# Optimization experiments

Hardware: AMD Instinct MI355X
Metric: run time of the kernel (lower is better)

Reference implementation:

```python
import jax, jax.numpy as jnp
from jax import lax

D_MODEL = 2048
BATCH = 2
SEQ = 4096
DEPTH = 1
DEC_BATCH = 32
DEC_SEQ = 1
PAST_LEN = 16384

HEAD_DIM = 64
N_Q_HEADS = 16
N_KV_HEADS = 4
Q_PER_KV = N_Q_HEADS // N_KV_HEADS
D_ATTN = N_Q_HEADS * HEAD_DIM
D_KV = N_KV_HEADS * HEAD_DIM
WINDOW = 128
ATTN_BLOCK = 128
ROPE_THETA = 10000.0
D_RNN = 1024
N_RNN_BLOCKS = 16
RNN_BLOCK = D_RNN // N_RNN_BLOCKS
CONV_WIDTH = 4
LRU_C = 8.0
D_FF = 5632
N_MOD = 9
EPS = 1e-6
D_IN = D_ATTN + 2 * D_KV + 2 * D_RNN + 2 * D_MODEL
SPLITS = (D_ATTN, D_ATTN + D_KV, D_ATTN + 2 * D_KV, D_ATTN + 2 * D_KV + D_RNN,
          D_ATTN + 2 * D_KV + 2 * D_RNN, D_ATTN + 2 * D_KV + 2 * D_RNN + D_MODEL)


def rmsnorm(x, g):
    xf = x.astype(jnp.float32)
    y = xf * lax.rsqrt(jnp.mean(xf * xf, axis=-1, keepdims=True) + EPS)
    return (y * g.astype(jnp.float32)).astype(x.dtype)


def modulate(x, g, shift, scale):
    return rmsnorm(x, g) * (1 + scale) + shift


def swiglu(x, w1, w3, w2):
    return (jax.nn.silu(x @ w1) * (x @ w3)) @ w2


def rope(x, pos):
    half = HEAD_DIM // 2
    inv = ROPE_THETA ** (-jnp.arange(half, dtype=jnp.float32) * 2.0 / HEAD_DIM)
    ang = pos.astype(jnp.float32)[:, None] * inv[None, :]
    cos = jnp.cos(ang)[:, None, :]
    sin = jnp.sin(ang)[:, None, :]
    xf = x.astype(jnp.float32)
    x1, x2 = xf[..., :half], xf[..., half:]
    return jnp.concatenate([x1 * cos - x2 * sin, x2 * cos + x1 * sin], axis=-1).astype(x.dtype)


def sink_softmax(s, sinks):
    sk = sinks.astype(jnp.float32).reshape(N_KV_HEADS, Q_PER_KV, 1, 1)
    m = jnp.maximum(jnp.max(s, axis=-1, keepdims=True), sk)
    p = jnp.exp(s - m)
    return p / (jnp.sum(p, axis=-1, keepdims=True) + jnp.exp(sk - m))


def window_attn_prompt(q, k, v, sinks):
    B, S = q.shape[0], q.shape[1]
    nb = S // ATTN_BLOCK
    qb = q.reshape(B, nb, ATTN_BLOCK, N_KV_HEADS, Q_PER_KV, HEAD_DIM)
    kb = k.reshape(B, nb, ATTN_BLOCK, N_KV_HEADS, HEAD_DIM)
    vb = v.reshape(B, nb, ATTN_BLOCK, N_KV_HEADS, HEAD_DIM)
    pad = ((0, 0), (1, 0), (0, 0), (0, 0), (0, 0))
    kk = jnp.concatenate([jnp.pad(kb[:, :-1], pad), kb], axis=2)
    vv = jnp.concatenate([jnp.pad(vb[:, :-1], pad), vb], axis=2)
    i = jnp.arange(ATTN_BLOCK)[:, None]
    j = jnp.arange(2 * ATTN_BLOCK)[None, :]
    rel = ATTN_BLOCK + i - j
    band = (rel >= 0) & (rel < WINDOW)
    blk = jnp.arange(nb)[:, None, None]
    mask = band[None] & ((blk > 0) | (j[None] >= ATTN_BLOCK))
    s = jnp.einsum('bnqkgd,bnjkd->bnkgqj', qb, kk).astype(jnp.float32) * (HEAD_DIM ** -0.5)
    s = jnp.where(mask[None, :, None, None], s, -jnp.inf)
    p = sink_softmax(s, sinks).astype(v.dtype)
    o = jnp.einsum('bnkgqj,bnjkd->bnqkgd', p, vv)
    return o.reshape(B, S, D_ATTN)


def window_attn_sample(q, k_new, v_new, k_buf, v_buf, sinks):
    DB, T = q.shape[0], q.shape[1]
    kk = jnp.concatenate([k_buf, k_new], axis=1)
    vv = jnp.concatenate([v_buf, v_new], axis=1)
    nbuf = k_buf.shape[1]
    qpos = PAST_LEN + jnp.arange(T)
    kpos = jnp.concatenate([PAST_LEN - nbuf + jnp.arange(nbuf), PAST_LEN + jnp.arange(T)])
    rel = qpos[:, None] - kpos[None, :]
    mask = (rel >= 0) & (rel < WINDOW)
    qg = q.reshape(DB, T, N_KV_HEADS, Q_PER_KV, HEAD_DIM)
    s = jnp.einsum('btkgd,bjkd->bkgtj', qg, kk).astype(jnp.float32) * (HEAD_DIM ** -0.5)
    s = jnp.where(mask[None, None, None], s, -jnp.inf)
    p = sink_softmax(s, sinks).astype(v_new.dtype)
    o = jnp.einsum('bkgtj,bjkd->btkgd', p, vv)
    return o.reshape(DB, T, D_ATTN)


def causal_conv(x, buf, w, b):
    T = x.shape[1]
    xp = jnp.concatenate([buf, x], axis=1)
    y = b
    for t in range(CONV_WIDTH):
        y = y + xp[:, t:t + T] * w[t]
    return y, xp[:, -(CONV_WIDTH - 1):]


def rglru(x, h0, w_rg, b_rg, w_ig, b_ig, lam):
    B, T, _ = x.shape
    xb = x.reshape(B, T, N_RNN_BLOCKS, RNN_BLOCK)
    r = jax.nn.sigmoid(jnp.einsum('bthi,hij->bthj', xb, w_rg).reshape(B, T, D_RNN) + b_rg)
    ig = jax.nn.sigmoid(jnp.einsum('bthi,hij->bthj', xb, w_ig).reshape(B, T, D_RNN) + b_ig)
    log_a = -LRU_C * r.astype(jnp.float32) * jax.nn.softplus(-lam.astype(jnp.float32))
    a = jnp.exp(log_a)
    u = jnp.sqrt(-jnp.expm1(2.0 * log_a)) * (ig * x).astype(jnp.float32)
    u = u.at[:, 0].add(a[:, 0] * h0.astype(jnp.float32))

    def combine(e, l):
        return e[0] * l[0], l[0] * e[1] + l[1]

    _, h = lax.associative_scan(combine, (a, u), axis=1)
    h = h.astype(x.dtype)
    return h, h[:, -1]


def trunk_layer(x, c, pos, conv_buf, h0, k_buf, v_buf, prompt, p):
    mod = jax.nn.silu(c) @ p['w_ada'] + p['b_ada']
    sh1, sc1, ga1, shm, scm, gam, sh2, sc2, ga2 = jnp.split(mod[:, None, :], N_MOD, axis=-1)
    x = x + 0.5 * ga1 * swiglu(modulate(x, p['g_norm_ffn1'], sh1, sc1), p['ffn1_w1'], p['ffn1_w3'], p['ffn1_w2'])
    h = modulate(x, p['g_norm_mix'], shm, scm)
    z = h @ p['w_in']
    q, k, v, rx, rg, g_att, g_rnn = jnp.split(z, SPLITS, axis=-1)
    B, T = x.shape[0], x.shape[1]
    q = rope(rmsnorm(q.reshape(B, T, N_Q_HEADS, HEAD_DIM), p['g_q']), pos)
    k = rope(rmsnorm(k.reshape(B, T, N_KV_HEADS, HEAD_DIM), p['g_k']), pos)
    v = v.reshape(B, T, N_KV_HEADS, HEAD_DIM)
    if prompt:
        o_att = window_attn_prompt(q, k, v, p['sinks'])
        k_state, v_state = k[:, -WINDOW:], v[:, -WINDOW:]
    else:
        o_att = window_attn_sample(q, k, v, k_buf, v_buf, p['sinks'])
        k_state, v_state = k, v
    xc, conv_state = causal_conv(rx, conv_buf, p['conv_w'], p['conv_b'])
    hr, h_last = rglru(xc, h0, p['w_rg'], p['b_rg'], p['w_ig'], p['b_ig'], p['lru_lambda'])
    o_rnn = hr * jax.nn.gelu(rg)
    mix = jax.nn.sigmoid(g_att) * (o_att @ p['w_pa']) + jax.nn.sigmoid(g_rnn) * (o_rnn @ p['w_pr'])
    x = x + gam * (mix @ p['w_out'])
    x = x + 0.5 * ga2 * swiglu(modulate(x, p['g_norm_ffn2'], sh2, sc2), p['ffn2_w1'], p['ffn2_w3'], p['ffn2_w2'])
    return x, k_state, v_state, h_last, conv_state


def setup_inputs(seed: int = 0) -> dict:
    key = jax.random.key(seed)
    ks = jax.random.split(key, 40)
    f32 = jnp.float32

    def nrm(k, shape, scale):
        return jax.random.normal(k, shape, f32) * scale

    a = jax.random.uniform(ks[30], (DEPTH, D_RNN), f32, minval=0.9, maxval=0.999)
    s = a ** 0.125
    lru_lambda = jnp.log(s) - jnp.log1p(-s)
    return {
        'x_prompt': nrm(ks[0], (BATCH, SEQ, D_MODEL), 1.0),
        'x_sample': nrm(ks[1], (DEC_BATCH, DEC_SEQ, D_MODEL), 1.0),
        'c_prompt': nrm(ks[2], (BATCH, D_MODEL), 1.0),
        'c_sample': nrm(ks[3], (DEC_BATCH, D_MODEL), 1.0),
        'cache_k': nrm(ks[4], (DEPTH, DEC_BATCH, WINDOW, N_KV_HEADS, HEAD_DIM), 1.0),
        'cache_v': nrm(ks[5], (DEPTH, DEC_BATCH, WINDOW, N_KV_HEADS, HEAD_DIM), 1.0),
        'state_h': nrm(ks[6], (DEPTH, DEC_BATCH, D_RNN), 0.5),
        'state_conv': nrm(ks[7], (DEPTH, DEC_BATCH, CONV_WIDTH - 1, D_RNN), 1.0),
        'w_ada': nrm(ks[8], (DEPTH, D_MODEL, N_MOD * D_MODEL), D_MODEL ** -0.5),
        'b_ada': nrm(ks[9], (DEPTH, N_MOD * D_MODEL), 0.02),
        'g_norm_ffn1': 1.0 + nrm(ks[10], (DEPTH, D_MODEL), 0.02),
        'g_norm_mix': 1.0 + nrm(ks[11], (DEPTH, D_MODEL), 0.02),
        'g_norm_ffn2': 1.0 + nrm(ks[12], (DEPTH, D_MODEL), 0.02),
        'ffn1_w1': nrm(ks[13], (DEPTH, D_MODEL, D_FF), D_MODEL ** -0.5),
        'ffn1_w3': nrm(ks[14], (DEPTH, D_MODEL, D_FF), D_MODEL ** -0.5),
        'ffn1_w2': nrm(ks[15], (DEPTH, D_FF, D_MODEL), D_FF ** -0.5),
        'ffn2_w1': nrm(ks[16], (DEPTH, D_MODEL, D_FF), D_MODEL ** -0.5),
        'ffn2_w3': nrm(ks[17], (DEPTH, D_MODEL, D_FF), D_MODEL ** -0.5),
        'ffn2_w2': nrm(ks[18], (DEPTH, D_FF, D_MODEL), D_FF ** -0.5),
        'w_in': nrm(ks[19], (DEPTH, D_MODEL, D_IN), D_MODEL ** -0.5),
        'g_q': 1.0 + nrm(ks[20], (DEPTH, HEAD_DIM), 0.02),
        'g_k': 1.0 + nrm(ks[21], (DEPTH, HEAD_DIM), 0.02),
        'sinks': nrm(ks[22], (DEPTH, N_Q_HEADS), 0.5),
        'conv_w': nrm(ks[23], (DEPTH, CONV_WIDTH, D_RNN), CONV_WIDTH ** -0.5),
        'conv_b': nrm(ks[24], (DEPTH, D_RNN), 0.02),
        'w_rg': nrm(ks[25], (DEPTH, N_RNN_BLOCKS, RNN_BLOCK, RNN_BLOCK), RNN_BLOCK ** -0.5),
        'b_rg': nrm(ks[26], (DEPTH, D_RNN), 0.02),
        'w_ig': nrm(ks[27], (DEPTH, N_RNN_BLOCKS, RNN_BLOCK, RNN_BLOCK), RNN_BLOCK ** -0.5),
        'b_ig': nrm(ks[28], (DEPTH, D_RNN), 0.02),
        'lru_lambda': lru_lambda,
        'w_pa': nrm(ks[31], (DEPTH, D_ATTN, D_MODEL), D_ATTN ** -0.5),
        'w_pr': nrm(ks[32], (DEPTH, D_RNN, D_MODEL), D_RNN ** -0.5),
        'w_out': nrm(ks[33], (DEPTH, D_MODEL, D_MODEL), D_MODEL ** -0.5),
    }
# ... rest of the reference not shown
```

## Files before the change

### kernel.hip

```cpp
#include <hip/hip_runtime.h>
#include <hip/hip_cooperative_groups.h>
#include <cstdio>
#include <cstdint>
#include <cmath>
namespace pg8 {
#define PG8_LAS __attribute__((address_space(3)))
typedef unsigned short bf16_t;
typedef short bf16x8 __attribute__((ext_vector_type(8)));
typedef float f32x4 __attribute__((ext_vector_type(4)));
typedef unsigned u32x4 __attribute__((ext_vector_type(4)));
constexpr int BM = 256, BK = 64, HALF = 128, HTB = HALF * BK * 2  , STAGE_BYTES = 8 * HTB, NXCD = 8, WGM = 8;

__host__ __device__ __forceinline__ int lds_byte(int r, int c) { const int st = (r >> 4) * 2 + (c >> 5), rr = r & 15, cc = c & 31, ob = rr * 64 + cc * 2; return st * 1024 + (ob ^ (((ob >> 9) & 1) << 5)); }
__host__ __device__ __forceinline__ void stage_rc(int b, int& R, int& C) { const int st = b / 1024, sb = b % 1024, swz = sb ^ (((sb >> 9) & 1) << 5); R = (st >> 1) * 16 + swz / 64; C = (st & 1) * 32 + (swz % 64) / 2; }
__host__ __device__ __forceinline__ int perm32(int rho) { const int n = rho >> 4, i = rho & 15; return 8 * (i >> 2) + 4 * n + (i & 3); }

struct Unit { int pm, pn; };
struct Gemm { const bf16_t* A; const bf16_t* Bt; int M, N, K; };

struct StaticOrder {
    int nM, nN, nwg, G, c;
    __host__ __device__ void init(int M, int N, int G_, int c_) { nM = M / BM; nN = N / BM; nwg = nM * nN; G = G_; c = c_; }
    __host__ __device__ bool next(int i, Unit& u) const {
        const long L = (long)i * G + c; if (L >= nwg) return false;
// ... 214 lines not shown
                    for (int n = 0; n < 2; ++n) acc[a][b][m][n] = (f32x4){0.f, 0.f, 0.f, 0.f};
        cur = nxt; cA = nA; cB = nB; ++ui;
        if constexpr (ALIGN_EPI) { if (wr == 1) PG8_BAR; }
    }
    PG8_WAIT_V(0);
    if constexpr (!ALIGN_EPI) { if (wr == 0) PG8_BAR; }
    PG8_BAR;
    if constexpr (Epi::AFTER_DRAIN) { E.fused(acc, cur, wr, wc, fr, fq, lds, wid, lane); S.done(cur); }
#undef PG8_SA
#undef PG8_SB
#undef PG8_STAGE
#undef PG8_LDA
#undef PG8_LDB
#undef PG8_MMA
#undef PG8_WAIT_V
#undef PG8_WAIT_L
#undef PG8_BAR
#undef PG8_SCHED
}
}
namespace cg = cooperative_groups;
#ifndef MK_ONE_LAUNCH
#define MK_ONE_LAUNCH 1
#endif
constexpr int NWAVES = 8, NTHREADS = 512;
constexpr int DM = 2048, SEQ = 4096, MPROMPT = 8192, NSAMP = 32, MROWS = 8224, MPAD = 8448;
constexpr int DFF = 5632, DIN = 7680, DATT = 1024, DRNN = 1024, MODW = 18432, NBROW = 34;
constexpr int ZQ = 0, ZK = 1024, ZV = 1280, ZRX = 1536, ZRG = 2560, ZGA = 3584, ZGR = 5632;
constexpr int NCHUNK = 64, TCHUNK = 64;
constexpr float EPSN = 1e-6f;
constexpr size_t O_Y = 0, O_KP = 16842752, O_VP = 16908288, O_KS = 16973824, O_VS = 16982016, O_HP = 16990208, O_HS = 16992256, O_CP = 17025024, O_CS = 17031168, O_END = 17129472;
constexpr size_t MiB = 1u << 20;
constexpr size_t WS_W13A = 0, WS_W2A = 44 * MiB, WS_W13B = 66 * MiB, WS_W2B = 110 * MiB, WS_WIN = 132 * MiB, WS_WPA = 162 * MiB, WS_WPR = 166 * MiB, WS_WOUT = 170 * MiB;
constexpr size_t WS_XN = 178 * MiB, WS_HZ = 211 * MiB, WS_X = 335 * MiB, WS_OATT = 401 * MiB, WS_ORNN = 418 * MiB, WS_MIX = 435 * MiB, WS_MOD = 468 * MiB, WS_ROPE = 471 * MiB;
constexpr size_t WS_CA = 473 * MiB, WS_CH = WS_CA + 512 * 1024, WS_BAR = 474 * MiB, WS_END = 475 * MiB;
constexpr int MISC_OFF = 147456 - 64;
constexpr int LDS_BYTES = 147456;

#define LAS __attribute__((address_space(3)))
typedef unsigned short bf16;
typedef unsigned v4u __attribute__((ext_vector_type(4)));
typedef unsigned v2u __attribute__((ext_vector_type(2)));
typedef float f32x4 __attribute__((ext_vector_type(4)));
typedef float f32x16 __attribute__((ext_vector_type(16)));
typedef short bf16x8 __attribute__((ext_vector_type(8)));
#define LDS_WAIT() asm volatile("s_waitcnt lgkmcnt(0)" ::: "memory")
#define MFMA32(a, b, c) __builtin_amdgcn_mfma_f32_32x32x16_bf16((a), (b), (c), 0, 0, 0)
#define MFMA16(a, b, c) __builtin_amdgcn_mfma_f32_16x16x32_bf16((a), (b), (c), 0, 0, 0)
__device__ __forceinline__ unsigned pk2(float lo, float hi) { return pg8::cvt_pk_bf16(lo, hi); }
__device__ __forceinline__ float bflo(unsigned w) { return __uint_as_float(w << 16); }
__device__ __forceinline__ float bfhi(unsigned w) { return __uint_as_float(w & 0xffff0000u); }
__device__ __forceinline__ float bf1(bf16 h) { return __uint_as_float((unsigned)h << 16); }
__device__ __forceinline__ float fsig(float x) { return __builtin_amdgcn_rcpf(1.f + __builtin_amdgcn_exp2f(-1.44269504f * x)); }
__device__ __forceinline__ float fexp(float x) { return __builtin_amdgcn_exp2f(1.44269504f * x); }
__device__ __forceinline__ float gelu_tanh(float x) { const float t = 0.7978845608f * (x + 0.044715f * x * x * x); return x * fsig(2.f * t); }
__device__ __forceinline__ bf16x8 pack8(const float (&v)[8]) { v4u p; p.x = pk2(v[0], v[1]); p.y = pk2(v[2], v[3]); p.z = pk2(v[4], v[5]); p.w = pk2(v[6], v[7]); return __builtin_bit_cast(bf16x8, p); }
__device__ __forceinline__ float wave_sum(float v) {
#pragma unroll
    for (int o = 1; o < 64; o <<= 1) v += __shfl_xor(v, o);
    return v;
}
__device__ __forceinline__ float wave_max(float v) {
#pragma unroll
    for (int o = 1; o < 64; o <<= 1) v = fmaxf(v, __shfl_xor(v, o));
    return v;
}

struct Args { const float* in[33]; float* out; unsigned char* ws; int ph_lo, ph_hi; };

__device__ __forceinline__ void transpose_item64(const float* __restrict__ W, int N, int K, bf16* __restrict__ WT, int k0, int n0, int drow0, LAS float* scr, int lane) {
    f32x4 v[16];
#pragma unroll
    for (int i = 0; i < 16; ++i) v[i] = *(const f32x4*)(W + (size_t)(k0 + (lane >> 4) + 4 * i) * N + n0 + (lane & 15) * 4);
#pragma unroll
    for (int i = 0; i < 16; ++i) { LAS float* s = scr + ((lane >> 4) + 4 * i) * 65 + (lane & 15) * 4; s[0] = v[i].x; s[1] = v[i].y; s[2] = v[i].z; s[3] = v[i].w; }
    LDS_WAIT();
    const int c = lane & 7;
#pragma unroll
    for (int j = 0; j < 8; ++j) { const int n = (lane >> 3) + 8 * j; const LAS float* s = scr + (8 * c) * 65 + n;
        v4u o; o.x = pk2(s[0], s[65]); o.y = pk2(s[2 * 65], s[3 * 65]); o.z = pk2(s[4 * 65], s[5 * 65]); o.w = pk2(s[6 * 65], s[7 * 65]);
        *(v4u*)(WT + (size_t)(drow0 + n) * K + k0 + 8 * c) = o; }
    LDS_WAIT();
}
__device__ __forceinline__ void ada_item(const Args& A, int nb, LAS float* red, float* MOD, int tid, int wave, int lane) {
    const float* cpv = A.in[2]; const float* csv = A.in[3]; const float* W = A.in[8]; const float* bias = A.in[9];
    const int n0 = nb * 64, kq = lane >> 4, l15 = lane & 15;
    f32x4 acc[3][4];
#pragma unroll
    for (int bt = 0; bt < 3; ++bt)
#pragma unroll
        for (int nt = 0; nt < 4; ++nt) acc[bt][nt] = (f32x4){0.f, 0.f, 0.f, 0.f};
    for (int ks = 0; ks < 8; ++ks) {
        const int k0 = wave * 256 + ks * 32 + 8 * kq;
        bf16x8 af[3];
#pragma unroll
        for (int bt = 0; bt < 3; ++bt) { const int b = 16 * bt + l15; float v[8];
            if (b < NBROW) { const float* cp = (b < 2 ? cpv + (size_t)b * DM : csv + (size_t)(b - 2) * DM) + k0; const f32x4 x0 = *(const f32x4*)cp, x1 = *(const f32x4*)(cp + 4);
                v[0] = x0.x * fsig(x0.x); v[1] = x0.y * fsig(x0.y); v[2] = x0.z * fsig(x0.z); v[3] = x0.w * fsig(x0.w); v[4] = x1.x * fsig(x1.x); v[5] = x1.y * fsig(x1.y); v[6] = x1.z * fsig(x1.z); v[7] = x1.w * fsig(x1.w); }
            else {
#pragma unroll
                for (int e = 0; e < 8; ++e) v[e] = 0.f; }
            af[bt] = pack8(v); }
#pragma unroll
        for (int nt = 0; nt < 4; ++nt) { const float* wp = W + (size_t)k0 * MODW + n0 + 16 * nt + l15; float v[8];
#pragma unroll
            for (int e = 0; e < 8; ++e) v[e] = wp[(size_t)e * MODW];
            const bf16x8 bfr = pack8(v);
#pragma unroll
            for (int bt = 0; bt < 3; ++bt) acc[bt][nt] = MFMA16(af[bt], bfr, acc[bt][nt]); }
    }
#pragma unroll
    for (int bt = 0; bt < 3; ++bt)
#pragma unroll
        for (int nt = 0; nt < 4; ++nt)
#pragma unroll
            for (int r = 0; r < 4; ++r) red[(wave * 48 + bt * 16 + nt * 4 + r) * 64 + lane] = acc[bt][nt][r];
    __syncthreads();
    for (int v = tid; v < 48 * 64; v += NTHREADS) { const int ln = v & 63, q = v >> 6, bt = q >> 4, nt = (q >> 2) & 3, r = q & 3; float s = 0.f;
#pragma unroll
        for (int w = 0; w < 8; ++w) s += red[(w * 48 + q) * 64 + ln];
        const int b = 16 * bt + 4 * (ln >> 4) + r, n = n0 + 16 * nt + (ln & 15);
        if (b < NBROW) MOD[(size_t)b * MODW + n] = s + bias[n]; }
    __syncthreads();
}
__device__ __forceinline__ void p0_prologue(const Args& A, LAS unsigned char* lds, int tid, int wave, int lane) {
    unsigned char* ws = A.ws;
    const int G = gridDim.x, bx = blockIdx.x;
    { float* rope = (float*)(ws + WS_ROPE);
      for (int i = bx * NTHREADS + tid; i < 4097 * 32; i += G * NTHREADS) { const int p = i >> 5, f = i & 31; const float pos = p < 4096 ? (float)p : 16384.f;
          const float inv = exp2f(-(float)f * (13.287712379549449f / 32.f)); const float ang = pos * inv; rope[p * 64 + f] = cosf(ang); rope[p * 64 + 32 + f] = sinf(ang); } }
    for (int nb = bx; nb < MODW / 64; nb += G) ada_item(A, nb, (LAS float*)lds, (float*)(ws + WS_MOD), tid, wave, lane);
    LAS float* scr = (LAS float*)(lds + wave * 16640);
    const int gw = bx * NWAVES + wave, NGW = G * NWAVES;
#define TR_MAT(Wp, WTp, Kv, Nv, kind) { constexpr int nblk = (Nv) / 64, items = ((Kv) / 64) * nblk; if (r < items) { const int kb = r / nblk, n0 = (r % nblk) * 64; \
        const int dr = (kind) == 0 ? n0 : (256 * (n0 >> 7) + (n0 & 127) + ((kind) == 2 ? 128 : 0)); transpose_item64((Wp), (Nv), (Kv), (bf16*)(WTp), kb * 64, n0, dr, scr, lane); continue; } r -= items; }
    constexpr int TOTAL = 6 * (DM / 64) * (DFF / 64) + (DM / 64) * (DIN / 64) + 2 * (DATT / 64) * (DM / 64) + (DM / 64) * (DM / 64);
    for (int it = gw; it < TOTAL; it += NGW) {
        int r = it;
        TR_MAT(A.in[13], ws + WS_W13A, DM, DFF, 1)
        TR_MAT(A.in[14], ws + WS_W13A, DM, DFF, 2)
        TR_MAT(A.in[15], ws + WS_W2A, DFF, DM, 0)
        TR_MAT(A.in[16], ws + WS_W13B, DM, DFF, 1)
        TR_MAT(A.in[17], ws + WS_W13B, DM, DFF, 2)
        TR_MAT(A.in[18], ws + WS_W2B, DFF, DM, 0)
        TR_MAT(A.in[19], ws + WS_WIN, DM, DIN, 0)
        TR_MAT(A.in[30], ws + WS_WPA, DATT, DM, 0)
        TR_MAT(A.in[31], ws + WS_WPR, DRNN, DM, 0)
        TR_MAT(A.in[32], ws + WS_WOUT, DM, DM, 0)
    }
#undef TR_MAT
}
__device__ __forceinline__ void norm_phase(const float* xp, const float* xs, const float* g, const float* MOD, int chunk_shift, bf16* XN, int wave, int lane) {
    const int gw = blockIdx.x * NWAVES + wave, NGW = gridDim.x * NWAVES;
    for (int row = gw; row < MROWS; row += NGW) {
        v2u* o8 = (v2u*)(XN + (size_t)row * DM) + lane;
        const float* xr = row < MPROMPT ? xp + (size_t)row * DM : xs + (size_t)(row - MPROMPT) * DM;
        const int br = row < MPROMPT ? (row >> 12) : (2 + row - MPROMPT);
        const float* sh = MOD + (size_t)br * MODW + chunk_shift * DM; const float* sc = sh + DM;
        f32x4 v[8]; float ss = 0.f;
#pragma unroll
        for (int j = 0; j < 8; ++j) { v[j] = *((const f32x4*)xr + lane + 64 * j); ss += (v[j].x * v[j].x + v[j].y * v[j].y) + (v[j].z * v[j].z + v[j].w * v[j].w); }
        const float rstd = rsqrtf(wave_sum(ss) * (1.f / DM) + EPSN);
#pragma unroll
        for (int j = 0; j < 8; ++j) { const int c = (lane + 64 * j) * 4; const f32x4 gg = *(const f32x4*)(g + c), s1 = *(const f32x4*)(sc + c), s0 = *(const f32x4*)(sh + c);
            const f32x4 y = (v[j] * rstd) * gg * (s1 + 1.f) + s0; o8[64 * j] = (v2u){pk2(y.x, y.y), pk2(y.z, y.w)}; }
    }
}
template <int NT> __device__ __forceinline__ void sgemm_acc(const bf16* A, int lda, const bf16* Bt, int K, const int (&nrow)[NT], f32x16 (&acc)[NT], int wave, int lane) {
    const int hh = lane >> 5, l31 = lane & 31, kw = K >> 3;
    const bf16* ap = A + (size_t)l31 * lda + wave * kw + 8 * hh;
    const bf16* bp[NT];
#pragma unroll
    for (int t = 0; t < NT; ++t) { bp[t] = Bt + (size_t)(nrow[t] + l31) * K + wave * kw + 8 * hh;
#pragma unroll
        for (int r = 0; r < 16; ++r) acc[t][r] = 0.f; }
    for (int k = 0; k < kw; k += 64) {
        bf16x8 a[4], b[NT][4];
#pragma unroll
        for (int i = 0; i < 4; ++i) { a[i] = *(const bf16x8*)(ap + k + 16 * i);
#pragma unroll
            for (int t = 0; t < NT; ++t) b[t][i] = *(const bf16x8*)(bp[t] + k + 16 * i); }
#pragma unroll
        for (int i = 0; i < 4; ++i)
#pragma unroll
            for (int t = 0; t < NT; ++t) acc[t] = MFMA32(a[i], b[t][i], acc[t]);
    }
}
template <int NT> __device__ __forceinline__ void sgemm_reduce(const f32x16 (&acc)[NT], LAS float* red, float (&out)[NT][2], int wave, int lane) {
#pragma unroll
    for (int t = 0; t < NT; ++t)
#pragma unroll
        for (int r = 0; r < 16; ++r) red[((wave * NT + t) * 16 + r) * 64 + lane] = acc[t][r];
    __syncthreads();
#pragma unroll
    for (int t = 0; t < NT; ++t)
#pragma unroll
        for (int i = 0; i < 2; ++i) { float s = 0.f;
#pragma unroll
            for (int w = 0; w < 8; ++w) s += red[((w * NT + t) * 16 + wave + 8 * i) * 64 + lane];
            out[t][i] = s; }
    __syncthreads();
}
#define SG_M(i) (8 * ((wave + 8 * (i)) >> 2) + 4 * (lane >> 5) + ((wave + 8 * (i)) & 3))
__device__ __forceinline__ void sg_ffn_up(const bf16* XN, const bf16* W13, bf16* HB, int item, LAS float* red, int wave, int lane) {
    const int c0 = 32 * item, pn = c0 >> 7, cc = c0 & 127; const int nrow[2] = {256 * pn + cc, 256 * pn + 128 + cc};
    f32x16 acc[2]; float o[2][2];
    sgemm_acc<2>(XN + (size_t)MPROMPT * DM, DM, W13, DM, nrow, acc, wave, lane); sgemm_reduce<2>(acc, red, o, wave, lane);
#pragma unroll
    for (int i = 0; i < 2; ++i) { const int m = SG_M(i); HB[(size_t)(MPROMPT + m) * DFF + c0 + (lane & 31)] = (bf16)(pk2(o[0][i] * fsig(o[0][i]) * o[1][i], 0.f) & 0xffffu); }
}
__device__ __forceinline__ void sg_res(const bf16* Arow, int K, const bf16* Bt, const float* base, float* out, const float* gate, float gs, int item, LAS float* red, int wave, int lane) {
    const int nrow[1] = {32 * item}; f32x16 acc[1]; float o[1][2];
    sgemm_acc<1>(Arow, K, Bt, K, nrow, acc, wave, lane); sgemm_reduce<1>(acc, red, o, wave, lane);
#pragma unroll
    for (int i = 0; i < 2; ++i) { const int m = SG_M(i), c = 32 * item + (lane & 31); out[(size_t)m * DM + c] = base[(size_t)m * DM + c] + gs * gate[(size_t)(2 + m) * MODW + c] * o[0][i]; }
}
__device__ __forceinline__ void sg_z(const bf16* XN, const bf16* Win, bf16* ZB, int item, LAS float* red, int wave, int lane) {
    const int nrow[1] = {32 * item}; f32x16 acc[1]; float o[1][2];
    sgemm_acc<1>(XN + (size_t)MPROMPT * DM, DM, Win, DM, nrow, acc, wave, lane); sgemm_reduce<1>(acc, red, o, wave, lane);
#pragma unroll
    for (int i = 0; i < 2; ++i) { const int m = SG_M(i); ZB[(size_t)(MPROMPT + m) * DIN + 32 * item + (lane & 31)] = (bf16)(pk2(o[0][i], 0.f) & 0xffffu); }
}
__device__ __forceinline__ void sg_mix(const bf16* OATT, const bf16* ORNN, const bf16* Wpa, const bf16* Wpr, const bf16* ZB, bf16* MIX, int item, LAS float* red, int wave, int lane) {
    const int nrow[1] = {32 * item}; f32x16 acc[1]; float oa[1][2], orr[1][2];
    sgemm_acc<1>(OATT + (size_t)MPROMPT * DATT, DATT, Wpa, DATT, nrow, acc, wave, lane); sgemm_reduce<1>(acc, red, oa, wave, lane);
    sgemm_acc<1>(ORNN + (size_t)MPROMPT * DRNN, DRNN, Wpr, DRNN, nrow, acc, wave, lane); sgemm_reduce<1>(acc, red, orr, wave, lane);
#pragma unroll
    for (int i = 0; i < 2; ++i) { const int m = SG_M(i), c = 32 * item + (lane & 31); const bf16* zr = ZB + (size_t)(MPROMPT + m) * DIN;
        MIX[(size_t)(MPROMPT + m) * DM + c] = (bf16)(pk2(fsig(bf1(zr[ZGA + c])) * oa[0][i] + fsig(bf1(zr[ZGR + c])) * orr[0][i], 0.f) & 0xffffu); }
}
template <int XORD> __device__ __forceinline__ void norm_rope_row(const bf16* rowp, int hh, const float* g, const float* rp, float scale, float (&o)[4][8]) {
    float v[4][8]; float ss = 0.f;
#pragma unroll
// ... 113 lines not shown
    const float snew = wave_sum(q * kn);
    wl[d] = q; LDS_WAIT();
    const float* ck = A.in[4] + (size_t)bs * 128 * 256 + kvh * 64; const float* cv = A.in[5] + (size_t)bs * 128 * 256 + kvh * 64;
    float s0 = 0.f, s1 = 0.f;
    { const float* k0 = ck + (size_t)lane * 256; const float* k1 = ck + (size_t)(lane + 64) * 256;
#pragma unroll
      for (int i = 0; i < 16; ++i) { const f32x4 qv = *(const LAS f32x4*)(wl + 4 * i), a = *(const f32x4*)(k0 + 4 * i), c = *(const f32x4*)(k1 + 4 * i);
          s0 += (qv.x * a.x + qv.y * a.y) + (qv.z * a.z + qv.w * a.w); s1 += (qv.x * c.x + qv.y * c.y) + (qv.z * c.z + qv.w * c.w); } }
    if (lane == 0) s0 = snew;
    const float sink = A.in[22][head];
    const float mx = fmaxf(wave_max(fmaxf(s0, s1)), sink);
    const float p0 = fexp(s0 - mx), p1 = fexp(s1 - mx);
    const float inv = 1.f / (wave_sum(p0 + p1) + fexp(sink - mx));
    wl[64 + lane] = p0; wl[128 + lane] = p1; LDS_WAIT();
    float o = wl[64] * vn;
#pragma unroll 8
    for (int j = 1; j < 128; ++j) o += wl[64 + j] * cv[(size_t)j * 256 + d];
    OATT[row * DATT + head * 64 + d] = (bf16)(pk2(o * inv, 0.f) & 0xffffu);
    LDS_WAIT();
}
template <bool FINAL> __device__ __forceinline__ void rnn_item(const Args& A, LAS float* xcs  , int b, int c, int hb, int lane) {
    unsigned char* ws = A.ws; const bf16* Z = (const bf16*)(ws + WS_HZ); bf16* ORNN = (bf16*)(ws + WS_ORNN); float* CA = (float*)(ws + WS_CA); float* CH = (float*)(ws + WS_CH);
    const int hh = lane >> 5, l31 = lane & 31, t00 = c * TCHUNK, ch0 = hb * 64;
    const float* cw = A.in[23] + ch0; const float* cbp = A.in[24] + ch0;
#pragma unroll 1
    for (int tt = 0; tt < 2; ++tt) {
        const int t = t00 + 32 * tt + l31; const bf16* zr = Z + ((size_t)b * SEQ + t) * DIN + ZRX + ch0 + 8 * hh;
#pragma unroll 2
        for (int ks = 0; ks < 4; ++ks) {
            const v4u z0 = {0u, 0u, 0u, 0u};
            const v4u x0 = *(const v4u*)(zr + 16 * ks), x1 = t >= 1 ? *(const v4u*)(zr + 16 * ks - DIN) : z0, x2 = t >= 2 ? *(const v4u*)(zr + 16 * ks - 2 * DIN) : z0, x3 = t >= 3 ? *(const v4u*)(zr + 16 * ks - 3 * DIN) : z0;
            const int cg = 8 * hh + 16 * ks; float xc[8];
#pragma unroll
            for (int q = 0; q < 2; ++q) { const f32x4 w0 = *(const f32x4*)(cw + cg + 4 * q), w1 = *(const f32x4*)(cw + DRNN + cg + 4 * q), w2 = *(const f32x4*)(cw + 2 * DRNN + cg + 4 * q), w3 = *(const f32x4*)(cw + 3 * DRNN + cg + 4 * q), bb = *(const f32x4*)(cbp + cg + 4 * q);
                const unsigned a0 = q == 0 ? x0.x : x0.z, a1 = q == 0 ? x0.y : x0.w, b0 = q == 0 ? x1.x : x1.z, b1 = q == 0 ? x1.y : x1.w, c0 = q == 0 ? x2.x : x2.z, c1 = q == 0 ? x2.y : x2.w, d0 = q == 0 ? x3.x : x3.z, d1 = q == 0 ? x3.y : x3.w;
                xc[4 * q + 0] = bb.x + w3.x * bflo(a0) + w2.x * bflo(b0) + w1.x * bflo(c0) + w0.x * bflo(d0);
                xc[4 * q + 1] = bb.y + w3.y * bfhi(a0) + w2.y * bfhi(b0) + w1.y * bfhi(c0) + w0.y * bfhi(d0);
                xc[4 * q + 2] = bb.z + w3.z * bflo(a1) + w2.z * bflo(b1) + w1.z * bflo(c1) + w0.z * bflo(d1);
                xc[4 * q + 3] = bb.w + w3.w * bfhi(a1) + w2.w * bfhi(b1) + w1.w * bfhi(c1) + w0.w * bfhi(d1); }
#pragma unroll
            for (int e = 0; e < 8; ++e) xcs[(32 * tt + l31) * 65 + cg + e] = xc[e];
            if (FINAL && c == NCHUNK - 1 && tt == 1 && l31 >= 29) { float* cp = A.out + O_CP + ((size_t)b * 3 + (l31 - 29)) * DRNN + ch0 + cg;
                *(f32x4*)cp = (f32x4){bflo(x0.x), bfhi(x0.x), bflo(x0.y), bfhi(x0.y)}; *(f32x4*)(cp + 4) = (f32x4){bflo(x0.z), bfhi(x0.z), bflo(x0.w), bfhi(x0.w)}; }
        }
    }
    LDS_WAIT();
#pragma unroll 1
    for (int nt = 0; nt < 2; ++nt) {
        const int j = ch0 + 32 * nt + l31;
        bf16x8 wf[2][4];
#pragma unroll
        for (int gt = 0; gt < 2; ++gt) { const float* wg = A.in[gt == 0 ? 25 : 27] + (size_t)hb * 4096 + 32 * nt + l31;
#pragma unroll
            for (int ks = 0; ks < 4; ++ks) { float v[8];
#pragma unroll
                for (int e = 0; e < 8; ++e) v[e] = wg[(8 * hh + 16 * ks + e) * 64];
                wf[gt][ks] = pack8(v); } }
        const float brg = A.in[26][j], big = A.in[28][j], sp = log1pf(expf(-A.in[29][j]));
        float H = 0.f, Ap = 1.f;
        if (FINAL) { const float* pa = CA + (size_t)b * NCHUNK * DRNN + j; const float* ph = CH + (size_t)b * NCHUNK * DRNN + j;
            for (int c0 = 0; c0 < c; c0 += 8) { float ca[8], cv[8];
#pragma unroll
                for (int u = 0; u < 8; ++u) { ca[u] = pa[(size_t)(c0 + u) * DRNN]; cv[u] = ph[(size_t)(c0 + u) * DRNN]; }
#pragma unroll
                for (int u = 0; u < 8; ++u) H = (c0 + u < c) ? ca[u] * H + cv[u] : H; } }
#pragma unroll 1
        for (int tt = 0; tt < 2; ++tt) {
            const int t0 = t00 + 32 * tt;
            f32x16 ar, ai;
#pragma unroll
            for (int r = 0; r < 16; ++r) { ar[r] = 0.f; ai[r] = 0.f; }
#pragma unroll
            for (int ks = 0; ks < 4; ++ks) { float v[8];
#pragma unroll
                for (int e = 0; e < 8; ++e) v[e] = xcs[(32 * tt + l31) * 65 + 8 * hh + 16 * ks + e];
                const bf16x8 af = pack8(v); ar = MFMA32(af, wf[0][ks], ar); ai = MFMA32(af, wf[1][ks], ai); }
            float rgv[16];
            if (FINAL) {
#pragma unroll
                for (int r = 0; r < 16; ++r) { const int tk = 8 * (r >> 2) + 4 * hh + (r & 3); rgv[r] = bf1(Z[((size_t)b * SEQ + t0 + tk) * DIN + ZRG + j]); } }
#pragma unroll
            for (int r = 0; r < 16; ++r) { const int tk = 8 * (r >> 2) + 4 * hh + (r & 3);
                const float rg_ = fsig(ar[r] + brg), ig_ = fsig(ai[r] + big); const float la = -8.f * rg_ * sp; const float a = fexp(la);
                const float mult = sqrtf(fmaxf(-expm1f(2.f * la), 0.f)); ar[r] = a; ai[r] = mult * ig_ * xcs[(32 * tt + tk) * 65 + 32 * nt + l31]; }
            float Hs[4];
#pragma unroll
            for (int g4 = 0; g4 < 4; ++g4) { float Aa = 1.f, U = 0.f;
#pragma unroll
                for (int r4 = 0; r4 < 4; ++r4) { const float a = ar[4 * g4 + r4]; U = a * U + ai[4 * g4 + r4]; Aa *= a; }
                const float pA = __shfl_xor(Aa, 32), pU = __shfl_xor(U, 32);
                const float A0 = hh == 0 ? Aa : pA, U0 = hh == 0 ? U : pU, A1 = hh == 0 ? pA : Aa, U1 = hh == 0 ? pU : U;
                const float Hs0 = H; H = A0 * H + U0; const float Hs1 = H; H = A1 * H + U1; Hs[g4] = hh == 0 ? Hs0 : Hs1; Ap *= A0 * A1; }
            if (FINAL) {
#pragma unroll
                for (int g4 = 0; g4 < 4; ++g4) { float h = Hs[g4];
#pragma unroll
                    for (int r4 = 0; r4 < 4; ++r4) { const int r = 4 * g4 + r4, tk = 8 * g4 + 4 * hh + r4; h = ar[r] * h + ai[r];
                        ORNN[((size_t)b * SEQ + t0 + tk) * DRNN + j] = (bf16)(pk2(h * gelu_tanh(rgv[r]), 0.f) & 0xffffu); } } }
        }
        if (!FINAL) { if (hh == 0) { const size_t o = ((size_t)b * NCHUNK + c) * DRNN + j; CA[o] = Ap; CH[o] = H; } }
        else if (c == NCHUNK - 1 && hh == 0) A.out[O_HP + (size_t)b * DRNN + j] = H;
    }
    LDS_WAIT();
}
__device__ __forceinline__ void rnn_sample_item(const Args& A, int bs, int hb, int lane) {
    unsigned char* ws = A.ws; const bf16* Z = (const bf16*)(ws + WS_HZ); bf16* ORNN = (bf16*)(ws + WS_ORNN);
    const int ch = hb * 64 + lane; const size_t row = MPROMPT + bs;
    const float* sc = A.in[7] + (size_t)bs * 3 * DRNN + ch; const float b0 = sc[0], b1 = sc[DRNN], b2 = sc[2 * DRNN];
    const float rx = bf1(Z[row * DIN + ZRX + ch]), rg = bf1(Z[row * DIN + ZRG + ch]);
    const float xc = A.in[24][ch] + A.in[23][ch] * b0 + A.in[23][DRNN + ch] * b1 + A.in[23][2 * DRNN + ch] * b2 + A.in[23][3 * DRNN + ch] * rx;
    const float* wr = A.in[25] + (size_t)hb * 4096 + lane; const float* wi = A.in[27] + (size_t)hb * 4096 + lane;
    float ar = A.in[26][ch], ai = A.in[28][ch];
#pragma unroll 16
    for (int i = 0; i < 64; ++i) { const float xi = __shfl(xc, i); ar += xi * wr[i * 64]; ai += xi * wi[i * 64]; }
    const float rg_ = fsig(ar), ig_ = fsig(ai), la = -8.f * rg_ * log1pf(expf(-A.in[29][ch])), a = expf(la), mult = sqrtf(fmaxf(-expm1f(2.f * la), 0.f));
    const float h = a * A.in[6][(size_t)bs * DRNN + ch] + mult * ig_ * xc;
    A.out[O_HS + (size_t)bs * DRNN + ch] = h;
    ORNN[row * DRNN + ch] = (bf16)(pk2(h * gelu_tanh(rg), 0.f) & 0xffffu);
    float* co = A.out + O_CS + (size_t)bs * 3 * DRNN + ch; co[0] = b1; co[DRNN] = b2; co[2 * DRNN] = rx;
}

#define XB_TMO      128
#define XB_XCNT(j)  (256  + 64 * (j))
#define XB_XSUB(j)  (1280 + 64 * (j))
#define XB_XGEN(j)  (2304 + 64 * (j))
#define XB_TOP      3328
#define XB_TOPGEN   3392
#define XCD_BAR_WORDS 3456
#define XB_SPIN_CAP (1u << 18)

__device__ __forceinline__ unsigned xb_ld(unsigned* p)              { return __hip_atomic_load(p, __ATOMIC_RELAXED, __HIP_MEMORY_SCOPE_AGENT); }
__device__ __forceinline__ unsigned xb_add(unsigned* p, unsigned v) { return __hip_atomic_fetch_add(p, v, __ATOMIC_RELAXED, __HIP_MEMORY_SCOPE_AGENT); }
__device__ __forceinline__ unsigned xb_xcc_id() { return (unsigned)__builtin_amdgcn_s_getreg((3 << 11) | 20) & 0xFu; }
#define XB_SPIN(cond, bar) do { unsigned _sp = 0; while (cond) { __builtin_amdgcn_s_sleep(1); \
    if ((++_sp & 255u) == 0u) { if (xb_ld(&(bar)[XB_TMO])) break; if (_sp > XB_SPIN_CAP) { atomicAdd(&(bar)[XB_TMO], 1u); break; } } } } while (0)

struct XcdBarrier {
    unsigned* bar; unsigned x;
    volatile LAS unsigned* st;
};

__device__ __forceinline__ XcdBarrier xcd_barrier_post(unsigned* bar, volatile LAS unsigned* st) {
    XcdBarrier b; b.bar = bar; b.x = xb_xcc_id(); b.st = st;
    if (threadIdx.x == 0) (void)xb_add(&bar[XB_XCNT(b.x)], 1u);
    return b;
}
__device__ __forceinline__ void xcd_barrier_complete(unsigned* bar, unsigned x, unsigned& nloc, unsigned& nx) {
    const unsigned G = gridDim.x * gridDim.y * gridDim.z;
    unsigned sum, cnt, mine, sp = 0u;
    for (;;) {
        sum = 0u; cnt = 0u; mine = 0u;
#pragma unroll
        for (unsigned j = 0; j < 16; ++j) { const unsigned c = xb_ld(&bar[XB_XCNT(j)]); sum += c; cnt += (c > 0u) ? 1u : 0u; mine = (j == x) ? c : mine; }
        if (sum == G) break;
        __builtin_amdgcn_s_sleep(1);
        if ((++sp & 255u) == 0u) { if (xb_ld(&bar[XB_TMO])) break; if (sp > XB_SPIN_CAP) { atomicAdd(&bar[XB_TMO], 1u); break; } }
    }
    nloc = mine > 0u ? mine : 1u; nx = cnt > 0u ? cnt : 1u;
}

__device__ __forceinline__ void xcd_barrier(const XcdBarrier& b) {
    asm volatile("s_waitcnt vmcnt(0)" ::: "memory");
    __syncthreads();
    if (threadIdx.x == 0) {
        unsigned* bar = b.bar;
        __builtin_amdgcn_s_waitcnt(0);
        unsigned nloc = b.st[0], nx = b.st[1];
        if (nloc == 0u) { xcd_barrier_complete(bar, b.x, nloc, nx); b.st[0] = nloc; b.st[1] = nx; }
        const unsigned old = xb_add(&bar[XB_XSUB(b.x)], 1u);
        const unsigned gen = old / nloc;
        if (old + 1u == (gen + 1u) * nloc) {
            __builtin_amdgcn_fence(__ATOMIC_RELEASE, "agent");
            asm volatile("s_waitcnt vmcnt(0)" ::: "memory");
            const unsigned og = xb_add(&bar[XB_TOP], 1u);
            const unsigned tg = og / nx;
            if (og + 1u == (tg + 1u) * nx) xb_add(&bar[XB_TOPGEN], 1u);
            else XB_SPIN(xb_ld(&bar[XB_TOPGEN]) == tg, bar);
            __builtin_amdgcn_fence(__ATOMIC_ACQUIRE, "agent");
            xb_add(&bar[XB_XGEN(b.x)], 1u);
            asm volatile("s_waitcnt vmcnt(0)" ::: "memory");
        } else {
            XB_SPIN(xb_ld(&bar[XB_XGEN(b.x)]) == gen, bar);
            __builtin_amdgcn_fence(__ATOMIC_ACQUIRE, "agent");
            asm volatile("s_waitcnt vmcnt(0)" ::: "memory");
        }
    }
    __syncthreads();
}

__global__ void __launch_bounds__(NTHREADS, 2) mk_fwd(Args args) {
    extern __shared__ __attribute__((aligned(16))) unsigned char lds_raw[];
    LAS unsigned char* lds = (LAS unsigned char*)lds_raw;
    const int tid = threadIdx.x, lane = tid & 63, wave = __builtin_amdgcn_readfirstlane(tid >> 6);
    const int G = gridDim.x, bx = blockIdx.x;
    unsigned char* ws = args.ws;
    const int lo = args.ph_lo, hi = args.ph_hi;
    if (tid < 16) ((LAS unsigned*)(lds + MISC_OFF))[tid] = 0u;
    __syncthreads();
    if (hi > 1000) cg::this_grid().sync();
    XcdBarrier bar; bar.bar = (unsigned*)(ws + WS_BAR); bar.x = 0; bar.st = nullptr;
    if (hi - lo > 1) bar = xcd_barrier_post((unsigned*)(ws + WS_BAR), (volatile LAS unsigned*)(lds + MISC_OFF));
    bf16* XN = (bf16*)(ws + WS_XN); bf16* HB = (bf16*)(ws + WS_HZ); bf16* ZB = (bf16*)(ws + WS_HZ); float* XB = (float*)(ws + WS_X); float* MOD = (float*)(ws + WS_MOD);
    bf16* OATT = (bf16*)(ws + WS_OATT); bf16* ORNN = (bf16*)(ws + WS_ORNN); bf16* MIX = (bf16*)(ws + WS_MIX);
#ifndef PH_MASK
#define PH_MASK 0x1fff
#endif
#define IN(k) (((PH_MASK >> (k)) & 1) && lo <= (k) && (k) < hi)
#define SEAM(k) do { if (IN(k) && IN((k) + 1)) { xcd_barrier(bar); } } while (0)

    if (IN(0)) { p0_prologue(args, lds, tid, wave, lane); } SEAM(0);
    if (IN(1)) { norm_phase(args.in[0], args.in[1], args.in[10], MOD, 0, XN, wave, lane); } SEAM(1);
    LAS float* red = (LAS float*)lds;
    const float* MODS = MOD;
    if (IN(2)) { for (int it = bx - 128; it >= 0 && it < DFF / 32; it += 128) sg_ffn_up(XN, (const bf16*)(ws + WS_W13A), HB, it, red, wave, lane);
        pg8::Gemm g{XN, (const bf16*)(ws + WS_W13A), MPROMPT, 2 * DFF, DM}; pg8::StaticOrder S; S.init(MPROMPT, 2 * DFF, G, bx); pg8::EpiSwiGLU E{HB, DFF};
        pg8::gemm_phase<pg8::EpiSwiGLU, pg8::StaticOrder, true, true>(lds, g, S, E); } SEAM(2);
    if (IN(3)) { for (int it = bx; it < DM / 32; it += G) sg_res(HB + (size_t)MPROMPT * DFF, DFF, (const bf16*)(ws + WS_W2A), args.in[1], XB + (size_t)MPROMPT * DM, MODS + 2 * DM, 0.5f, it, red, wave, lane);
        pg8::Gemm g{HB, (const bf16*)(ws + WS_W2A), MPROMPT, DM, DFF}; pg8::StaticOrder S; S.init(MPROMPT, DM, G, bx); pg8::EpiRes E{args.in[0], args.in[1], XB, MOD + 2 * DM, 0.5f};
        pg8::gemm_phase<pg8::EpiRes, pg8::StaticOrder, true, true>(lds, g, S, E); } SEAM(3);
    if (IN(4)) { norm_phase(XB, XB + (size_t)MPROMPT * DM, args.in[11], MOD, 3, XN, wave, lane); } SEAM(4);
    if (IN(5)) { for (int it = bx - 192; it >= 0 && it < DIN / 32; it += 64) sg_z(XN, (const bf16*)(ws + WS_WIN), ZB, it, red, wave, lane);
        pg8::Gemm g{XN, (const bf16*)(ws + WS_WIN), MPROMPT, DIN, DM}; pg8::StaticOrder S; S.init(MPROMPT, DIN, G, bx); pg8::EpiBf16<0> E{ZB, DIN, nullptr, 0, 0, 1.f};
        pg8::gemm_phase<pg8::EpiBf16<0>, pg8::StaticOrder, true, true>(lds, g, S, E); } SEAM(5);
    if (IN(6)) {
#ifndef NO_ATTN
        for (int it = bx; it < 256; it += G) attn_item(args, lds, it >> 7, (it >> 2) & 31, it & 3, tid, wave, lane);
#endif
#ifndef NO_RNN
        for (int it = bx; it < 4 * NCHUNK; it += G) rnn_item<false>(args, (LAS float*)(lds + wave * 16640), it >> 7, (it >> 1) & 63, (it & 1) * 8 + wave, lane);
#endif
        __syncthreads();
#ifndef NO_SATTN
        for (int it = (G - 1 - bx) * NWAVES + wave; it < NSAMP * 16; it += G * NWAVES) attn_sample_item(args, (LAS float*)(lds + wave * 768), it >> 4, it & 15, lane);
#endif
    } SEAM(6);
    if (IN(7)) {
        for (int it = bx; it < 4 * NCHUNK; it += G) rnn_item<true>(args, (LAS float*)(lds + wave * 16640), it >> 7, (it >> 1) & 63, (it & 1) * 8 + wave, lane);
        for (int it = (G - 1 - bx) * NWAVES + wave; it < NSAMP * 16; it += G * NWAVES) rnn_sample_item(args, it >> 4, it & 15, lane);
        __syncthreads();
        pg8::Gemm g{OATT, (const bf16*)(ws + WS_WPA), MPROMPT, DM, DATT}; pg8::StaticOrder S; S.init(MPROMPT, DM, G, bx); pg8::EpiGateMix<false> E{MIX, ZB + ZGA};
        pg8::gemm_phase<pg8::EpiGateMix<false>, pg8::StaticOrder, true, true>(lds, g, S, E); } SEAM(7);
    if (IN(8)) { for (int it = bx; it < DM / 32; it += G) sg_mix(OATT, ORNN, (const bf16*)(ws + WS_WPA), (const bf16*)(ws + WS_WPR), ZB, MIX, it, red, wave, lane);
        pg8::Gemm g{ORNN, (const bf16*)(ws + WS_WPR), MPROMPT, DM, DRNN}; pg8::StaticOrder S; S.init(MPROMPT, DM, G, bx); pg8::EpiGateMix<true> E{MIX, ZB + ZGR};
        pg8::gemm_phase<pg8::EpiGateMix<true>, pg8::StaticOrder, true, true>(lds, g, S, E); } SEAM(8);
    if (IN(9)) { for (int it = bx; it < DM / 32; it += G) sg_res(MIX + (size_t)MPROMPT * DM, DM, (const bf16*)(ws + WS_WOUT), XB + (size_t)MPROMPT * DM, XB + (size_t)MPROMPT * DM, MODS + 5 * DM, 1.f, it, red, wave, lane);
        pg8::Gemm g{MIX, (const bf16*)(ws + WS_WOUT), MPROMPT, DM, DM}; pg8::StaticOrder S; S.init(MPROMPT, DM, G, bx); pg8::EpiRes E{XB, XB + (size_t)MPROMPT * DM, XB, MOD + 5 * DM, 1.f};
        pg8::gemm_phase<pg8::EpiRes, pg8::StaticOrder, true, true>(lds, g, S, E); } SEAM(9);
    if (IN(10)) { norm_phase(XB, XB + (size_t)MPROMPT * DM, args.in[12], MOD, 6, XN, wave, lane); } SEAM(10);
    if (IN(11)) { for (int it = bx - 128; it >= 0 && it < DFF / 32; it += 128) sg_ffn_up(XN, (const bf16*)(ws + WS_W13B), HB, it, red, wave, lane);
        pg8::Gemm g{XN, (const bf16*)(ws + WS_W13B), MPROMPT, 2 * DFF, DM}; pg8::StaticOrder S; S.init(MPROMPT, 2 * DFF, G, bx); pg8::EpiSwiGLU E{HB, DFF};
        pg8::gemm_phase<pg8::EpiSwiGLU, pg8::StaticOrder, true, true>(lds, g, S, E); } SEAM(11);
    if (IN(12)) { for (int it = bx; it < DM / 32; it += G) sg_res(HB + (size_t)MPROMPT * DFF, DFF, (const bf16*)(ws + WS_W2B), XB + (size_t)MPROMPT * DM, args.out + O_Y + (size_t)MPROMPT * DM, MODS + 8 * DM, 0.5f, it, red, wave, lane);
        pg8::Gemm g{HB, (const bf16*)(ws + WS_W2B), MPROMPT, DM, DFF}; pg8::StaticOrder S; S.init(MPROMPT, DM, G, bx); pg8::EpiRes E{XB, XB + (size_t)MPROMPT * DM, args.out + O_Y, MOD + 8 * DM, 0.5f};
        pg8::gemm_phase<pg8::EpiRes, pg8::StaticOrder, true, true>(lds, g, S, E); }
#undef IN
#undef SEAM
}

extern "C" void kernel_launch(void* const* d_in, const int* in_sizes, int n_in, void* d_out, int out_size, void* d_ws, size_t ws_size, hipStream_t stream) {
    static int grid = 0;
    if (grid == 0) {
        if (n_in != 33 || out_size != (int)O_END || ws_size < WS_END) { fprintf(stderr, "kernel_launch: unexpected shapes: n_in %d out %d ws %zu\n", n_in, out_size, ws_size); grid = -1; return; }
        int dev = 0, cus = 0, per_cu = 0;
        hipGetDevice(&dev); hipDeviceGetAttribute(&cus, hipDeviceAttributeMultiprocessorCount, dev);
        hipFuncSetAttribute((const void*)mk_fwd, hipFuncAttributeMaxDynamicSharedMemorySize, LDS_BYTES);
        hipOccupancyMaxActiveBlocksPerMultiprocessor(&per_cu, (const void*)mk_fwd, NTHREADS, LDS_BYTES);
        if (per_cu < 1) { fprintf(stderr, "kernel_launch: occupancy query says %d blocks per CU\n", per_cu); grid = -1; return; }
        grid = cus;
    }
    if (grid < 0) return;
    Args a{};
    for (int i = 0; i < 33; ++i) a.in[i] = (const float*)d_in[i];
    a.out = (float*)d_out; a.ws = (unsigned char*)d_ws;
#if MK_ONE_LAUNCH
    if (hipMemsetAsync((char*)d_ws + WS_BAR, 0, 65536, stream) != hipSuccess) { fprintf(stderr, "memset failed\n"); return; }
    a.ph_lo = 0; a.ph_hi = 13;
    void* kargs[] = {&a};
    hipError_t e = hipLaunchCooperativeKernel((const void*)mk_fwd, dim3(grid), dim3(NTHREADS), kargs, LDS_BYTES, stream);
    if (e != hipSuccess) fprintf(stderr, "cooperative launch failed: %s (grid %d)\n", hipGetErrorString(e), grid);
#else
    for (int p = 0; p < 13; ++p) { a.ph_lo = p; a.ph_hi = p + 1; hipLaunchKernelGGL(mk_fwd, dim3(grid), dim3(NTHREADS), LDS_BYTES, stream, a); }
#endif
}
```

Baseline: 1.812 ms.

## Spread weight transposes across later phases to overlap with idle blocks

The fp32-to-bf16 weight transposes no longer all run in the prologue. Only the first FFN up-projection stays there; the others move into later phases, run by blocks that are idle during the small-GEMM side work or after the attention and RNN work. This shortens the serial prologue and hides transpose time behind phases with spare blocks. The RG-LRU multiplier is now computed as sqrt(1-a^2) with a hardware sqrt instead of expm1f, and a REP_MASK debug macro is added for repeating phases (off by default). The risk is that the moved transposes lengthen the phases they land in, and the sqrt(1-a^2) form loses precision when a is close to 1.

```diff
diff --git a/kernel.hip b/kernel.hip
--- a/kernel.hip
+++ b/kernel.hip
@@ -320,6 +320,12 @@
         *(v4u*)(WT + (size_t)(drow0 + n) * K + k0 + 8 * c) = o; }
     LDS_WAIT();
 }
+template <int KIND> __device__ __forceinline__ void tr_matrix(const float* W, bf16* WT, int K, int N, int w, int NW, LAS float* scr, int lane) {
+    const int nblk = N >> 6, items = (K >> 6) * nblk;
+    for (int r = w; r < items; r += NW) { const int kb = r / nblk, n0 = (r - kb * nblk) * 64;
+        const int dr = KIND == 0 ? n0 : (256 * (n0 >> 7) + (n0 & 127) + (KIND == 2 ? 128 : 0));
+        transpose_item64(W, N, K, WT, kb * 64, n0, dr, scr, lane); }
+}
 __device__ __forceinline__ void ada_item(const Args& A, int nb, LAS float* red, float* MOD, int tid, int wave, int lane) {
     const float* cpv = A.in[2]; const float* csv = A.in[3]; const float* W = A.in[8]; const float* bias = A.in[9];
     const int n0 = nb * 64, kq = lane >> 4, l15 = lane & 15;
@@ -368,25 +374,8 @@
       for (int i = bx * NTHREADS + tid; i < 4097 * 32; i += G * NTHREADS) { const int p = i >> 5, f = i & 31; const float pos = p < 4096 ? (float)p : 16384.f;
           const float inv = exp2f(-(float)f * (13.287712379549449f / 32.f)); const float ang = pos * inv; rope[p * 64 + f] = cosf(ang); rope[p * 64 + 32 + f] = sinf(ang); } }
     for (int nb = bx; nb < MODW / 64; nb += G) ada_item(A, nb, (LAS float*)lds, (float*)(ws + WS_MOD), tid, wave, lane);
-    LAS float* scr = (LAS float*)(lds + wave * 16640);
-    const int gw = bx * NWAVES + wave, NGW = G * NWAVES;
-#define TR_MAT(Wp, WTp, Kv, Nv, kind) { constexpr int nblk = (Nv) / 64, items = ((Kv) / 64) * nblk; if (r < items) { const int kb = r / nblk, n0 = (r % nblk) * 64; \
-        const int dr = (kind) == 0 ? n0 : (256 * (n0 >> 7) + (n0 & 127) + ((kind) == 2 ? 128 : 0)); transpose_item64((Wp), (Nv), (Kv), (bf16*)(WTp), kb * 64, n0, dr, scr, lane); continue; } r -= items; }
-    constexpr int TOTAL = 6 * (DM / 64) * (DFF / 64) + (DM / 64) * (DIN / 64) + 2 * (DATT / 64) * (DM / 64) + (DM / 64) * (DM / 64);
-    for (int it = gw; it < TOTAL; it += NGW) {
-        int r = it;
-        TR_MAT(A.in[13], ws + WS_W13A, DM, DFF, 1)
-        TR_MAT(A.in[14], ws + WS_W13A, DM, DFF, 2)
-        TR_MAT(A.in[15], ws + WS_W2A, DFF, DM, 0)
-        TR_MAT(A.in[16], ws + WS_W13B, DM, DFF, 1)
-        TR_MAT(A.in[17], ws + WS_W13B, DM, DFF, 2)
-        TR_MAT(A.in[18], ws + WS_W2B, DFF, DM, 0)
-        TR_MAT(A.in[19], ws + WS_WIN, DM, DIN, 0)
-        TR_MAT(A.in[30], ws + WS_WPA, DATT, DM, 0)
-        TR_MAT(A.in[31], ws + WS_WPR, DRNN, DM, 0)
-        TR_MAT(A.in[32], ws + WS_WOUT, DM, DM, 0)
-    }
-#undef TR_MAT
+    tr_matrix<1>(A.in[13], (bf16*)(ws + WS_W13A), DM, DFF, bx * NWAVES + wave, G * NWAVES, (LAS float*)(lds + wave * 16640), lane);
+    tr_matrix<2>(A.in[14], (bf16*)(ws + WS_W13A), DM, DFF, bx * NWAVES + wave, G * NWAVES, (LAS float*)(lds + wave * 16640), lane);
 }
 __device__ __forceinline__ void norm_phase(const float* xp, const float* xs, const float* g, const float* MOD, int chunk_shift, bf16* XN, int wave, int lane) {
     const int gw = blockIdx.x * NWAVES + wave, NGW = gridDim.x * NWAVES;
@@ -666,7 +655,7 @@
 #pragma unroll
             for (int r = 0; r < 16; ++r) { const int tk = 8 * (r >> 2) + 4 * hh + (r & 3);
                 const float rg_ = fsig(ar[r] + brg), ig_ = fsig(ai[r] + big); const float la = -8.f * rg_ * sp; const float a = fexp(la);
-                const float mult = sqrtf(fmaxf(-expm1f(2.f * la), 0.f)); ar[r] = a; ai[r] = mult * ig_ * xcs[(32 * tt + tk) * 65 + 32 * nt + l31]; }
+                const float mult = __builtin_amdgcn_sqrtf(fmaxf(1.f - a * a, 0.f)); ar[r] = a; ai[r] = mult * ig_ * xcs[(32 * tt + tk) * 65 + 32 * nt + l31]; }
             float Hs[4];
 #pragma unroll
             for (int g4 = 0; g4 < 4; ++g4) { float Aa = 1.f, U = 0.f;
@@ -790,13 +779,19 @@
 #define PH_MASK 0x1fff
 #endif
 #define IN(k) (((PH_MASK >> (k)) & 1) && lo <= (k) && (k) < hi)
+#ifndef REP_MASK
+#define REP_MASK 0
+#endif
+#define REPS(k) for (int rep_ = 0; rep_ < 1 + ((REP_MASK >> (k)) & 1); ++rep_)
 #define SEAM(k) do { if (IN(k) && IN((k) + 1)) { xcd_barrier(bar); } } while (0)
 
-    if (IN(0)) { p0_prologue(args, lds, tid, wave, lane); } SEAM(0);
-    if (IN(1)) { norm_phase(args.in[0], args.in[1], args.in[10], MOD, 0, XN, wave, lane); } SEAM(1);
+    if (IN(0)) REPS(0) { p0_prologue(args, lds, tid, wave, lane); } SEAM(0);
+    if (IN(1)) REPS(1) { norm_phase(args.in[0], args.in[1], args.in[10], MOD, 0, XN, wave, lane); } SEAM(1);
     LAS float* red = (LAS float*)lds;
     const float* MODS = MOD;
     if (IN(2)) { for (int it = bx - 128; it >= 0 && it < DFF / 32; it += 128) sg_ffn_up(XN, (const bf16*)(ws + WS_W13A), HB, it, red, wave, lane);
+        if (bx >= 128) { const int w = (bx - 128) * NWAVES + wave; LAS float* scr = (LAS float*)(lds + wave * 16640);
+            tr_matrix<0>(args.in[15], (bf16*)(ws + WS_W2A), DFF, DM, w, 128 * NWAVES, scr, lane); tr_matrix<0>(args.in[19], (bf16*)(ws + WS_WIN), DM, DIN, w, 128 * NWAVES, scr, lane); __syncthreads(); }
         pg8::Gemm g{XN, (const bf16*)(ws + WS_W13A), MPROMPT, 2 * DFF, DM}; pg8::StaticOrder S; S.init(MPROMPT, 2 * DFF, G, bx); pg8::EpiSwiGLU E{HB, DFF};
         pg8::gemm_phase<pg8::EpiSwiGLU, pg8::StaticOrder, true, true>(lds, g, S, E); } SEAM(2);
     if (IN(3)) { for (int it = bx; it < DM / 32; it += G) sg_res(HB + (size_t)MPROMPT * DFF, DFF, (const bf16*)(ws + WS_W2A), args.in[1], XB + (size_t)MPROMPT * DM, MODS + 2 * DM, 0.5f, it, red, wave, lane);
@@ -804,9 +799,12 @@
         pg8::gemm_phase<pg8::EpiRes, pg8::StaticOrder, true, true>(lds, g, S, E); } SEAM(3);
     if (IN(4)) { norm_phase(XB, XB + (size_t)MPROMPT * DM, args.in[11], MOD, 3, XN, wave, lane); } SEAM(4);
     if (IN(5)) { for (int it = bx - 192; it >= 0 && it < DIN / 32; it += 64) sg_z(XN, (const bf16*)(ws + WS_WIN), ZB, it, red, wave, lane);
+        if (bx >= 192) { const int w = (bx - 192) * NWAVES + wave; LAS float* scr = (LAS float*)(lds + wave * 16640);
+            tr_matrix<0>(args.in[30], (bf16*)(ws + WS_WPA), DATT, DM, w, 64 * NWAVES, scr, lane); tr_matrix<0>(args.in[31], (bf16*)(ws + WS_WPR), DRNN, DM, w, 64 * NWAVES, scr, lane);
+            tr_matrix<0>(args.in[32], (bf16*)(ws + WS_WOUT), DM, DM, w, 64 * NWAVES, scr, lane); __syncthreads(); }
         pg8::Gemm g{XN, (const bf16*)(ws + WS_WIN), MPROMPT, DIN, DM}; pg8::StaticOrder S; S.init(MPROMPT, DIN, G, bx); pg8::EpiBf16<0> E{ZB, DIN, nullptr, 0, 0, 1.f};
         pg8::gemm_phase<pg8::EpiBf16<0>, pg8::StaticOrder, true, true>(lds, g, S, E); } SEAM(5);
-    if (IN(6)) {
+    if (IN(6)) REPS(6) {
 #ifndef NO_ATTN
         for (int it = bx; it < 256; it += G) attn_item(args, lds, it >> 7, (it >> 2) & 31, it & 3, tid, wave, lane);
 #endif
@@ -817,9 +815,13 @@
 #ifndef NO_SATTN
         for (int it = (G - 1 - bx) * NWAVES + wave; it < NSAMP * 16; it += G * NWAVES) attn_sample_item(args, (LAS float*)(lds + wave * 768), it >> 4, it & 15, lane);
 #endif
+        __syncthreads();
+        { const int w = bx * NWAVES + wave; LAS float* scr = (LAS float*)(lds + wave * 16640);
+          tr_matrix<1>(args.in[16], (bf16*)(ws + WS_W13B), DM, DFF, w, G * NWAVES, scr, lane); tr_matrix<2>(args.in[17], (bf16*)(ws + WS_W13B), DM, DFF, w, G * NWAVES, scr, lane);
+          tr_matrix<0>(args.in[18], (bf16*)(ws + WS_W2B), DFF, DM, w, G * NWAVES, scr, lane); }
     } SEAM(6);
     if (IN(7)) {
-        for (int it = bx; it < 4 * NCHUNK; it += G) rnn_item<true>(args, (LAS float*)(lds + wave * 16640), it >> 7, (it >> 1) & 63, (it & 1) * 8 + wave, lane);
+        REPS(7) for (int it = bx; it < 4 * NCHUNK; it += G) rnn_item<true>(args, (LAS float*)(lds + wave * 16640), it >> 7, (it >> 1) & 63, (it & 1) * 8 + wave, lane);
         for (int it = (G - 1 - bx) * NWAVES + wave; it < NSAMP * 16; it += G * NWAVES) rnn_sample_item(args, it >> 4, it & 15, lane);
         __syncthreads();
         pg8::Gemm g{OATT, (const bf16*)(ws + WS_WPA), MPROMPT, DM, DATT}; pg8::StaticOrder S; S.init(MPROMPT, DM, G, bx); pg8::EpiGateMix<false> E{MIX, ZB + ZGA};
```

Result: faster. 1.773 ms (-2.2%).
